# Performance work log

Hardware: AMD Instinct MI355X
Metric: run time of the kernel (lower is better)

## Reference

```python
"""Two-layer hybrid streaming encoder trunk, one inference step serving two request groups that share all weights.

Each layer:
  x += W_out( concat[ RG-LRU group (512), short gated conv group (256), chunked spatial-gating MLP group (256) ] )
       where all groups read slices of ONE combined input projection of RMSNorm(x)
  x += CrossAttn_4heads( RMSNorm(x), memory K/V )
  x += ConvFFN( RMSNorm(x) )   (gated MLP, causal depthwise conv width 3 on the gate branch)
Final RMSNorm.

Inputs:
  x_prompt (BATCH, SEQ, D_MODEL), x_sample (DEC_BATCH, DEC_SEQ, D_MODEL), mem_prompt (BATCH, 256, D_MODEL)
  cache_mem_k, cache_mem_v (DEPTH, DEC_BATCH, 256, 4, 256)
  state_conv_a (DEPTH, DEC_BATCH, 3, 512)     last 3 pre-conv rows of the RG-LRU branch
  state_h_a    (DEPTH, DEC_BATCH, 512)        RG-LRU hidden state
  state_conv_b (DEPTH, DEC_BATCH, 2, 256)     last 2 rows of C*(W_in x) of the short-conv mixer
  state_conv_ffn (DEPTH, DEC_BATCH, 2, D_FF)  last 2 up-projected gate rows of the ConvFFN
  followed by the weights.
Output tuple:
  (y_prompt (BATCH, SEQ, D_MODEL), y_sample (DEC_BATCH, DEC_SEQ, D_MODEL),
   new_conv_a_prompt (DEPTH, BATCH, 3, 512), new_h_a_prompt (DEPTH, BATCH, 512),
   new_conv_b_prompt (DEPTH, BATCH, 2, 256), new_conv_ffn_prompt (DEPTH, BATCH, 2, D_FF),
   new_mem_k_prompt, new_mem_v_prompt (DEPTH, BATCH, 256, 4, 256),
   new_conv_a_sample (DEPTH, DEC_BATCH, 3, 512), new_h_a_sample (DEPTH, DEC_BATCH, 512),
   new_conv_b_sample (DEPTH, DEC_BATCH, 2, 256), new_conv_ffn_sample (DEPTH, DEC_BATCH, 2, D_FF),
   new_v_chunk_sample (DEPTH, DEC_BATCH, DEC_SEQ, 256))
"""
import jax, jax.numpy as jnp
from jax import lax

D_MODEL = 1024
BATCH = 8
SEQ = 4096
DEPTH = 2
DEC_BATCH = 8
DEC_SEQ = 32

D_MIX = D_MODEL
A_WIDTH = D_MIX // 2
A_HEADS = 8
A_HD = A_WIDTH // A_HEADS
A_CONV = 4
RG_C = 8.0
B_WIDTH = D_MIX // 4
B_CONV = 3
C_WIDTH = D_MIX // 4
C_HEADS = 4
C_HD = C_WIDTH // C_HEADS
MLP_CHUNK = 128
N_MEM = 256
X_HEADS = 4
X_HD = D_MODEL // X_HEADS
D_FF = ((8 * D_MODEL // 3 + 127) // 128) * 128
FFN_CONV = 3
EPS = 1e-6
IN_COLS = 2 * A_WIDTH + 3 * B_WIDTH + 2 * C_WIDTH
SPLITS = (A_WIDTH, 2 * A_WIDTH, 2 * A_WIDTH + B_WIDTH, 2 * A_WIDTH + 2 * B_WIDTH,
          2 * A_WIDTH + 3 * B_WIDTH, 2 * A_WIDTH + 3 * B_WIDTH + C_WIDTH)


def rms_norm(x, g):
    x32 = x.astype(jnp.float32)
    y = x32 * lax.rsqrt(jnp.mean(x32 * x32, axis=-1, keepdims=True) + EPS)
    return (y * g.astype(jnp.float32)).astype(x.dtype)


def group_rms_norm(x, g):
    bsz, t, _ = x.shape
    xg = x.reshape(bsz, t, C_HEADS, C_HD).astype(jnp.float32)
    y = xg * lax.rsqrt(jnp.mean(xg * xg, axis=-1, keepdims=True) + EPS)
    return (y.reshape(bsz, t, C_WIDTH) * g.astype(jnp.float32)).astype(x.dtype)


def causal_dwconv(x, prev, w):
    width = w.shape[0]
    t = x.shape[1]
    xp = jnp.concatenate([prev.astype(x.dtype), x], axis=1)
    y = xp[:, 0:t] * w[0]
    for k in range(1, width):
        y = y + xp[:, k:k + t] * w[k]
    return y, xp[:, t:]


def rg_lru(x, h0, w_r, b_r, w_i, b_i, lam):
    bsz, t, _ = x.shape
    f32 = jnp.float32
    x32 = x.astype(f32)
    xh = x32.reshape(bsz, t, A_HEADS, A_HD)
    r = jax.nn.sigmoid(jnp.einsum('bthi,hij->bthj', xh, w_r.astype(f32)).reshape(bsz, t, A_WIDTH) + b_r.astype(f32))
    gi = jax.nn.sigmoid(jnp.einsum('bthi,hij->bthj', xh, w_i.astype(f32)).reshape(bsz, t, A_WIDTH) + b_i.astype(f32))
    log_a = -RG_C * r * jax.nn.softplus(-lam.astype(f32))
    a = jnp.exp(log_a)
    b = jnp.sqrt(-jnp.expm1(2.0 * log_a)) * (gi * x32)
    b = b.at[:, 0].add(a[:, 0] * h0.astype(f32))

    def combine(left, right):
        a_l, b_l = left
        a_r, b_rr = right
        return a_l * a_r, a_r * b_l + b_rr

    _, h = lax.associative_scan(combine, (a, b), axis=1)
    return h.astype(x.dtype), h[:, -1].astype(x.dtype)


def chunk_spatial_gate(u, v, w_s, b_s):
    bsz, t, _ = v.shape
    L = min(t, MLP_CHUNK)
    n = t // L
    mask = jnp.tril(jnp.ones((L, L), dtype=bool))
    w = jnp.where(mask, w_s[:, :L, :L], 0)
    vc = v.reshape(bsz, n, L, C_HEADS, C_HD)
    bias = jnp.transpose(b_s[:, :L])[None, None, :, :, None]
    mixed = jnp.einsum('hts,bnshc->bnthc', w, vc) + bias
    return u * mixed.reshape(bsz, t, C_WIDTH)


def memory_kv(mem, w_k, w_v):
    bsz, m, _ = mem.shape
    k = (mem @ w_k).reshape(bsz, m, X_HEADS, X_HD)
    v = (mem @ w_v).reshape(bsz, m, X_HEADS, X_HD)
    return k, v


def cross_attend(xn, k, v, w_q, w_o):
    bsz, t, _ = xn.shape
    f32 = jnp.float32
    q = (xn @ w_q).reshape(bsz, t, X_HEADS, X_HD)
    s = jnp.einsum('bthd,bmhd->bhtm', q.astype(f32), k.astype(f32)) * (X_HD ** -0.5)
    p = jax.nn.softmax(s, axis=-1)
    o = jnp.einsum('bhtm,bmhd->bthd', p, v.astype(f32)).astype(xn.dtype)
    return o.reshape(bsz, t, D_MODEL) @ w_o


def trunk_layer(x, mem_k, mem_v, conv_a_prev, h_prev, conv_b_prev, ffn_prev, lp):
    xn = rms_norm(x, lp['g_mix'])
    z = xn @ lp['w_in']
    xa, ga, xb, gb, gc, uc, vc = jnp.split(z, SPLITS, axis=-1)
    xa, conv_a_new = causal_dwconv(xa, conv_a_prev, lp['conv_a_w'])
    xa = xa + lp['conv_a_b']
    ha, h_new = rg_lru(xa, h_prev, lp['w_rg'], lp['b_rg'], lp['w_ig'], lp['b_ig'], lp['lam'])
    y_a = jax.nn.gelu(ga) * ha
    zb, conv_b_new = causal_dwconv(gc * xb, conv_b_prev, lp['conv_b_w'])
    y_b = gb * zb
    uc = jax.nn.gelu(uc)
    vc = group_rms_norm(jax.nn.gelu(vc), lp['g_v'])
    y_c = chunk_spatial_gate(uc, vc, lp['w_s'], lp['b_s'])
    x = x + jnp.concatenate([y_a, y_b, y_c], axis=-1) @ lp['w_out']
    x = x + cross_attend(rms_norm(x, lp['g_x']), mem_k, mem_v, lp['w_q'], lp['w_o'])
    gu = rms_norm(x, lp['g_ffn']) @ lp['w_up']
    g, u = jnp.split(gu, 2, axis=-1)
    g, ffn_new = causal_dwconv(g, ffn_prev, lp['conv_f_w'])
    x = x + (jax.nn.silu(g) * u) @ lp['w_down']
    return x, conv_a_new, h_new, conv_b_new, ffn_new, vc


def setup_inputs(seed: int = 0) -> dict:
    key = jax.random.key(seed)
    ks = iter(jax.random.split(key, 40))

    def nrm(shape, scale):
        return jax.random.normal(next(ks), shape, jnp.float32) * scale

    def gain(shape):
        return 1.0 + nrm(shape, 0.05)

    u = jax.random.uniform(next(ks), (DEPTH, A_WIDTH), jnp.float32, minval=0.9, maxval=0.999)
    a_base = u ** (1.0 / RG_C)
    lam = jnp.log(a_base) - jnp.log1p(-a_base)
    return {
        "x_prompt": nrm((BATCH, SEQ, D_MODEL), 1.0),
        "x_sample": nrm((DEC_BATCH, DEC_SEQ, D_MODEL), 1.0),
        "mem_prompt": nrm((BATCH, N_MEM, D_MODEL), 1.0),
        "cache_mem_k": nrm((DEPTH, DEC_BATCH, N_MEM, X_HEADS, X_HD), 1.0),
        "cache_mem_v": nrm((DEPTH, DEC_BATCH, N_MEM, X_HEADS, X_HD), 1.0),
        "state_conv_a": nrm((DEPTH, DEC_BATCH, A_CONV - 1, A_WIDTH), 1.0),
        "state_h_a": nrm((DEPTH, DEC_BATCH, A_WIDTH), 0.5),
        "state_conv_b": nrm((DEPTH, DEC_BATCH, B_CONV - 1, B_WIDTH), 1.0),
        "state_conv_ffn": nrm((DEPTH, DEC_BATCH, FFN_CONV - 1, D_FF), 1.0),
        "g_mix": gain((DEPTH, D_MODEL)),
        "w_in": nrm((DEPTH, D_MODEL, IN_COLS), D_MODEL ** -0.5),
        "conv_a_w": nrm((DEPTH, A_CONV, A_WIDTH), A_CONV ** -0.5),
        "conv_a_b": nrm((DEPTH, A_WIDTH), 0.02),
        "w_rg": nrm((DEPTH, A_HEADS, A_HD, A_HD), A_HD ** -0.5),
        "b_rg": nrm((DEPTH, A_WIDTH), 0.02),
        "w_ig": nrm((DEPTH, A_HEADS, A_HD, A_HD), A_HD ** -0.5),
        "b_ig": nrm((DEPTH, A_WIDTH), 0.02),
        "lam": lam,
        "conv_b_w": nrm((DEPTH, B_CONV, B_WIDTH), B_CONV ** -0.5),
        "g_v": gain((DEPTH, C_WIDTH)),
        "w_s": nrm((DEPTH, C_HEADS, MLP_CHUNK, MLP_CHUNK), 0.5 * MLP_CHUNK ** -0.5),
        "b_s": 1.0 + nrm((DEPTH, C_HEADS, MLP_CHUNK), 0.1),
        "w_out": nrm((DEPTH, D_MIX, D_MODEL), D_MIX ** -0.5),
        "g_x": gain((DEPTH, D_MODEL)),
        "w_q": nrm((DEPTH, D_MODEL, D_MODEL), D_MODEL ** -0.5),
        "w_k": nrm((DEPTH, D_MODEL, D_MODEL), D_MODEL ** -0.5),
        "w_v": nrm((DEPTH, D_MODEL, D_MODEL), D_MODEL ** -0.5),
        "w_o": nrm((DEPTH, D_MODEL, D_MODEL), D_MODEL ** -0.5),
        "g_ffn": gain((DEPTH, D_MODEL)),
        "w_up": nrm((DEPTH, D_MODEL, 2 * D_FF), D_MODEL ** -0.5),
        "conv_f_w": nrm((DEPTH, FFN_CONV, D_FF), FFN_CONV ** -0.5),
        "w_down": nrm((DEPTH, D_FF, D_MODEL), D_FF ** -0.5),
        "g_final": gain((D_MODEL,)),
    }


def reference(x_prompt, x_sample, mem_prompt, cache_mem_k, cache_mem_v, state_conv_a, state_h_a,
              state_conv_b, state_conv_ffn, g_mix, w_in, conv_a_w, conv_a_b, w_rg, b_rg, w_ig, b_ig,
              lam, conv_b_w, g_v, w_s, b_s, w_out, g_x, w_q, w_k, w_v, w_o, g_ffn, w_up, conv_f_w,
              w_down, g_final):
    bp = x_prompt.shape[0]
    xp, xs = x_prompt, x_sample
    p_ca, p_h, p_cb, p_cf, p_mk, p_mv = [], [], [], [], [], []
    s_ca, s_h, s_cb, s_cf, s_vc = [], [], [], [], []
    for l in range(DEPTH):
        lp = dict(g_mix=g_mix[l], w_in=w_in[l], conv_a_w=conv_a_w[l], conv_a_b=conv_a_b[l],
                  w_rg=w_rg[l], b_rg=b_rg[l], w_ig=w_ig[l], b_ig=b_ig[l], lam=lam[l],
                  conv_b_w=conv_b_w[l], g_v=g_v[l], w_s=w_s[l], b_s=b_s[l], w_out=w_out[l],
                  g_x=g_x[l], w_q=w_q[l], w_o=w_o[l], g_ffn=g_ffn[l], w_up=w_up[l],
                  conv_f_w=conv_f_w[l], w_down=w_down[l])
        mk, mv = memory_kv(mem_prompt, w_k[l], w_v[l])
        dt = xp.dtype
        xp, ca, hh, cb, cf, _ = trunk_layer(
            xp, mk, mv,
            jnp.zeros((bp, A_CONV - 1, A_WIDTH), dt), jnp.zeros((bp, A_WIDTH), dt),
            jnp.zeros((bp, B_CONV - 1, B_WIDTH), dt), jnp.zeros((bp, FFN_CONV - 1, D_FF), dt), lp)
        p_ca.append(ca); p_h.append(hh); p_cb.append(cb); p_cf.append(cf); p_mk.append(mk); p_mv.append(mv)
        xs, ca2, hh2, cb2, cf2, vc2 = trunk_layer(
            xs, cache_mem_k[l], cache_mem_v[l], state_conv_a[l], state_h_a[l],
            state_conv_b[l], state_conv_ffn[l], lp)
        s_ca.append(ca2); s_h.append(hh2); s_cb.append(cb2); s_cf.append(cf2); s_vc.append(vc2)
    y_prompt = rms_norm(xp, g_final)
    y_sample = rms_norm(xs, g_final)
    return (y_prompt, y_sample,
            jnp.stack(p_ca), jnp.stack(p_h), jnp.stack(p_cb), jnp.stack(p_cf), jnp.stack(p_mk), jnp.stack(p_mv),
            jnp.stack(s_ca), jnp.stack(s_h), jnp.stack(s_cb), jnp.stack(s_cf), jnp.stack(s_vc))
```

## Files before the change

### kernel.hip

```cpp
#include <hip/hip_runtime.h>
#include <hip/hip_cooperative_groups.h>
#include <cstdio>
#include <cstdint>
namespace cg = cooperative_groups;
#ifndef PROBE
#define PROBE 0
#endif

#define LAS __attribute__((address_space(3)))
typedef unsigned short bf16_t;
typedef short bf16x8 __attribute__((ext_vector_type(8)));
typedef float f32x4 __attribute__((ext_vector_type(4)));
typedef float f32x2 __attribute__((ext_vector_type(2)));
typedef unsigned u32x4 __attribute__((ext_vector_type(4)));
typedef unsigned u32x2 __attribute__((ext_vector_type(2)));

constexpr int D = 1024, BP = 8, SEQ = 4096, BS = 8, TS = 32, DEPTH = 2;
constexpr int MP = BP * SEQ, MS = BS * TS, MT = MP + MS;
constexpr int INC = 2304, DFF = 2816, NMEM = 256, AW = 512, BW = 256, CW = 256;
constexpr int Z_XA = 0, Z_GA = 512, Z_XB = 1024, Z_GB = 1280, Z_GC = 1536, Z_UC = 1792, Z_VC = 2048;
constexpr float EPS = 1e-6f;
constexpr int NWAVES = 8, NTHREADS = 512;

constexpr size_t O_YP = 0, O_YS = O_YP + (size_t)MP * D, O_CAP = O_YS + (size_t)MS * D, O_HAP = O_CAP + DEPTH * BP * 3 * AW,
                 O_CBP = O_HAP + DEPTH * BP * AW, O_CFP = O_CBP + DEPTH * BP * 2 * BW, O_MKP = O_CFP + DEPTH * BP * 2 * DFF,
                 O_MVP = O_MKP + (size_t)DEPTH * BP * NMEM * D, O_CAS = O_MVP + (size_t)DEPTH * BP * NMEM * D, O_HAS = O_CAS + DEPTH * BS * 3 * AW,
                 O_CBS = O_HAS + DEPTH * BS * AW, O_CFS = O_CBS + DEPTH * BS * 2 * BW, O_VCS = O_CFS + DEPTH * BS * 2 * DFF,
                 O_END = O_VCS + DEPTH * BS * TS * CW;

constexpr size_t MiB = 1u << 20;
constexpr size_t WS_WIN = 0, WS_WOUT = 5 * MiB, WS_WQ = 7 * MiB, WS_WK = 9 * MiB, WS_WV = 11 * MiB, WS_WO = 13 * MiB, WS_WUP = 15 * MiB, WS_WDN = 26 * MiB;
constexpr size_t WS_MEMB = 32 * MiB, WS_KBP = 36 * MiB, WS_VTP = 40 * MiB, WS_KBS = 44 * MiB, WS_VTS = 48 * MiB, WS_WST = 52 * MiB, WS_GT = WS_WST + 131072, WS_AGG = 53 * MiB, WS_SS = 54 * MiB + 256 * 1024, WS_BAR = 55 * MiB + 512 * 1024;
constexpr size_t WS_XN = 56 * MiB, WS_BIG = 121 * MiB;
constexpr size_t B_Z = WS_BIG, B_HLOC = WS_BIG + 146 * MiB, B_PCUM = WS_BIG + 211 * MiB, B_Y = WS_BIG + 276 * MiB;
constexpr size_t B_Q = WS_BIG, B_P = WS_BIG + 65 * MiB, B_O = WS_BIG + 130 * MiB, B_PS = WS_BIG + 195 * MiB;
constexpr size_t B_GU = WS_BIG;
constexpr size_t B_GUS = WS_BIG + 200 * MiB;
constexpr size_t B_SBG = WS_BIG + 204 * MiB, B_SBU = WS_BIG + 207 * MiB, B_SBL = WS_BIG + 210 * MiB;
constexpr size_t WS_END = WS_BIG + (size_t)MT * 2 * DFF * 2;
constexpr size_t WS_SSP = 476 * MiB;
static_assert(WS_END <= WS_SSP && WS_SSP + (size_t)7 * MT * 64 <= 512 * MiB, "workspace");
static_assert(WS_XN + (size_t)MT * D * 2 <= WS_BIG, "xn");
constexpr size_t WSEL1 = 480 * MiB, KSEL1 = 418 * MiB;
static_assert(WS_WDN + (size_t)D * DFF * 2 + WSEL1 <= 512 * MiB && WS_KBS + KSEL1 >= WS_BIG + 341 * MiB && WS_GT + 131072 + KSEL1 <= WS_SSP, "second buffer set");

constexpr int LDS_RING = 131072, LDS_EX = LDS_RING, LDS_MISC = LDS_EX + 8192, LDS_BYTES = 147456;

enum { I_XP = 0, I_XS, I_MEM, I_CK, I_CV, I_SCA, I_SHA, I_SCB, I_SCF, I_GMIX, I_WIN, I_CAW, I_CAB, I_WRG, I_BRG, I_WIG, I_BIG, I_LAM, I_CBW, I_GV, I_WS, I_BSS,
       I_WOUT, I_GX, I_WQ, I_WK, I_WV, I_WO, I_GFFN, I_WUP, I_CFW, I_WDN, I_GFIN, N_IN };

struct Args { const float* in[N_IN]; float* out; unsigned char* ws; };

__device__ __forceinline__ unsigned f2bf(float f) { unsigned u = __builtin_bit_cast(unsigned, f); return (u + 0x7fffu + ((u >> 16) & 1u)) >> 16; }
__device__ __forceinline__ unsigned pk2(float lo, float hi) { return f2bf(lo) | (f2bf(hi) << 16); }
__device__ __forceinline__ float bf2f(unsigned v) { return __builtin_bit_cast(float, v << 16); }
__device__ __forceinline__ float bflo(unsigned w) { return __builtin_bit_cast(float, w << 16); }
__device__ __forceinline__ float bfhi(unsigned w) { return __builtin_bit_cast(float, w & 0xffff0000u); }
__device__ __forceinline__ unsigned cvt_pk_bf16(float lo, float hi) { unsigned r; asm volatile("v_cvt_pk_bf16_f32 %0, %1, %2" : "=v"(r) : "v"(lo), "v"(hi)); return r; }
__device__ __forceinline__ float fexp(float x) { return __builtin_amdgcn_exp2f(x * 1.4426950408889634f); }
__device__ __forceinline__ float sigm(float x) { return __builtin_amdgcn_rcpf(1.0f + fexp(-x)); }
__device__ __forceinline__ float gelu_t(float x) { const float u = 0.7978845608028654f * (x + 0.044715f * x * x * x); return x * sigm(2.0f * u); }
__device__ __forceinline__ float silu(float x) { return x * sigm(x); }
__device__ __forceinline__ float shx(float v, int m, int lane) { return __builtin_bit_cast(float, __builtin_amdgcn_ds_bpermute((lane ^ m) << 2, __builtin_bit_cast(int, v))); }
__device__ __forceinline__ float wave_sum(float v, int lane) {
#pragma unroll
    for (int o = 1; o < 64; o <<= 1) v += shx(v, o, lane);
    return v;
}
#define LDS_WAIT() asm volatile("s_waitcnt lgkmcnt(0)" ::: "memory")
__device__ __forceinline__ float ss_rstd(f32x4 p) { return 1.0f / sqrtf(((p[0] + p[1]) + (p[2] + p[3])) * (1.f / 1024.f) + 1e-6f); }
__device__ __forceinline__ int opaque_tid(int wave_s) { int l; asm volatile("v_mbcnt_lo_u32_b32 %0, -1, 0\n\tv_mbcnt_hi_u32_b32 %0, -1, %0" : "=v"(l)); return wave_s * 64 + l; }

namespace pg8 {
constexpr int BM = 256, BK = 64, HALF = 128, HTB = HALF * BK * 2, NXCD = 8, WGM = 8;
__device__ __forceinline__ int lds_byte(int r, int c) { const int st = (r >> 4) * 2 + (c >> 5), rr = r & 15, cc = c & 31, ob = rr * 64 + cc * 2; return st * 1024 + (ob ^ (((ob >> 9) & 1) << 5)); }
// ... 361 lines not shown
        if ((++sp & 255u) == 0u) { if (xb_ld(&bar[XB_TMO])) break; if (sp > XB_SPIN_CAP) { atomicAdd(&bar[XB_TMO], 1u); break; } }
    }
    nloc = mine > 0u ? mine : 1u; nx = cnt > 0u ? cnt : 1u;
}
__device__ __forceinline__ void xcd_barrier(const XcdBarrier& b) {
    asm volatile("s_waitcnt vmcnt(0)" ::: "memory");
    __syncthreads();
    if (threadIdx.x == 0) {
        unsigned* bar = b.bar;
        __builtin_amdgcn_s_waitcnt(0);
        unsigned nloc = b.st[0], nx = b.st[1];
        if (nloc == 0u) { xcd_barrier_complete(bar, b.x, nloc, nx); b.st[0] = nloc; b.st[1] = nx; }
        const unsigned old = xb_add(&bar[XB_XSUB(b.x)], 1u);
        const unsigned gen = old / nloc;
        if (old + 1u == (gen + 1u) * nloc) {
            __builtin_amdgcn_fence(__ATOMIC_RELEASE, "agent");
            asm volatile("s_waitcnt vmcnt(0)" ::: "memory");
            const unsigned og = xb_add(&bar[XB_TOP], 1u);
            const unsigned tg = og / nx;
            if (og + 1u == (tg + 1u) * nx) xb_add(&bar[XB_TOPGEN], 1u);
            else XB_SPIN(xb_ld(&bar[XB_TOPGEN]) == tg, bar);
            __builtin_amdgcn_fence(__ATOMIC_ACQUIRE, "agent");
            xb_add(&bar[XB_XGEN(b.x)], 1u);
            asm volatile("s_waitcnt vmcnt(0)" ::: "memory");
        } else {
            XB_SPIN(xb_ld(&bar[XB_XGEN(b.x)]) == gen, bar);
            __builtin_amdgcn_fence(__ATOMIC_ACQUIRE, "agent");
            asm volatile("s_waitcnt vmcnt(0)" ::: "memory");
        }
    }
    __syncthreads();
}

__device__ __forceinline__ void transpose_item(const float* W, int K, int N, bf16_t* WT, LAS float* scr, int item, int lane, const float* gain = nullptr, int gu = 0) {
    const int nblk = N / 32, kb = item / nblk, nb = item % nblk, k0 = 64 * kb, n0 = 32 * nb;
    {
        f32x4 v[8];
#pragma unroll
        for (int i = 0; i < 8; ++i) v[i] = *(const f32x4*)(W + (size_t)(k0 + (lane >> 3) + 8 * i) * N + n0 + (lane & 7) * 4);
#pragma unroll
        for (int i = 0; i < 8; ++i) { const int kk = (lane >> 3) + 8 * i; f32x4 w = v[i]; if (gain) w = w * gain[k0 + kk];
            LAS float* d = scr + kk * 33 + (lane & 7) * 4; d[0] = w[0]; d[1] = w[1]; d[2] = w[2]; d[3] = w[3]; }
    }
    LDS_WAIT();
    const int c = lane & 7;
#pragma unroll
    for (int j = 0; j < 4; ++j) { const int n = (lane >> 3) + 8 * j; const LAS float* s = scr + (8 * c) * 33 + n;
        u32x4 o; o.x = pk2(s[0 * 33], s[1 * 33]); o.y = pk2(s[2 * 33], s[3 * 33]); o.z = pk2(s[4 * 33], s[5 * 33]); o.w = pk2(s[6 * 33], s[7 * 33]);
        int drow = n0 + n; if (gu) { const int up = drow >= gu, f = up ? drow - gu : drow; drow = ((f >> 7) << 8) + (up << 7) + (f & 127); }
        *(u32x4*)(WT + (size_t)drow * K + k0 + 8 * c) = o; }
    LDS_WAIT();
}

__device__ __forceinline__ void first_rows(const float* Xp, const float* Xs, bf16_t* XNo, float* ss, int gw, int NGW, int lane) {
    for (int m0 = gw; m0 < MT; m0 += 2 * NGW) {
        const int m1 = m0 + NGW; const bool two = m1 < MT; const int mb = two ? m1 : m0;
        const f32x4* xa = (const f32x4*)(m0 < MP ? Xp + (size_t)m0 * D : Xs + (size_t)(m0 - MP) * D) + lane;
        const f32x4* xb = (const f32x4*)(mb < MP ? Xp + (size_t)mb * D : Xs + (size_t)(mb - MP) * D) + lane;
        f32x4 va[4], vb[4]; float sa = 0.f, sb = 0.f;
#pragma unroll
        for (int j = 0; j < 4; ++j) { va[j] = xa[64 * j]; vb[j] = xb[64 * j]; }
#pragma unroll
        for (int j = 0; j < 4; ++j) { sa += (va[j].x * va[j].x + va[j].y * va[j].y) + (va[j].z * va[j].z + va[j].w * va[j].w); sb += (vb[j].x * vb[j].x + vb[j].y * vb[j].y) + (vb[j].z * vb[j].z + vb[j].w * vb[j].w); }
        sa = wave_sum(sa, lane); sb = wave_sum(sb, lane);
        if (lane < 4) { ss[(size_t)m0 * 4 + lane] = lane == 0 ? sa : 0.f; if (two) ss[(size_t)m1 * 4 + lane] = lane == 0 ? sb : 0.f; }
        u32x2* oa = (u32x2*)(XNo + (size_t)m0 * D) + lane; u32x2* ob = (u32x2*)(XNo + (size_t)mb * D) + lane;
#pragma unroll
        for (int j = 0; j < 4; ++j) { u32x2 w; w.x = pk2(va[j].x, va[j].y); w.y = pk2(va[j].z, va[j].w); oa[64 * j] = w; if (two) { w.x = pk2(vb[j].x, vb[j].y); w.y = pk2(vb[j].z, vb[j].w); ob[64 * j] = w; } }
    }
}

typedef __attribute__((address_space(4))) const unsigned char* kptr_t;
typedef const float* cfp_t; typedef float* fp_t; typedef unsigned char* ucp_t;
#define INP(k) (*(const __attribute__((address_space(4))) cfp_t*)(kp + 8 * (k)))
#define X out
#define WIN_T ((bf16_t*)(ws + WS_WIN + wsel))
#define WOUT_T ((bf16_t*)(ws + WS_WOUT + wsel))
#define WQ_T ((bf16_t*)(ws + WS_WQ + wsel))
#define WK_T ((bf16_t*)(ws + WS_WK + wsel))
#define WV_T ((bf16_t*)(ws + WS_WV + wsel))
#define WO_T ((bf16_t*)(ws + WS_WO + wsel))
#define WUP_T ((bf16_t*)(ws + WS_WUP + wsel))
#define WDN_T ((bf16_t*)(ws + WS_WDN + wsel))
#define MEMB ((bf16_t*)(ws + WS_MEMB))
#define KBP ((bf16_t*)(ws + WS_KBP))
#define VTP ((bf16_t*)(ws + WS_VTP))
#define KBS ((bf16_t*)(ws + WS_KBS + ksel))
#define VTS ((bf16_t*)(ws + WS_VTS + ksel))
#define WST ((bf16_t*)(ws + WS_WST + ksel))
#define AGG ((float*)(ws + WS_AGG))
#define SSQ(i) ((float*)(ws + WS_SSP) + (size_t)(i) * MT * 4)
#define GT_R ((bf16_t*)(ws + WS_GT + ksel))
#define GT_I ((bf16_t*)(ws + WS_GT + 65536 + ksel))
#define XN ((bf16_t*)(ws + WS_XN))
#define gZ ((bf16_t*)(ws + B_Z))
#define HLOC ((float*)(ws + B_HLOC))
#define PCUM ((float*)(ws + B_PCUM))
#define gY ((bf16_t*)(ws + B_Y))
#define gQ ((bf16_t*)(ws + B_Q))
#define gP ((bf16_t*)(ws + B_P))
#define gO ((bf16_t*)(ws + B_O))
#define PS ((bf16_t*)(ws + B_PS))
#define GU ((bf16_t*)(ws + B_GU))
#define GUS ((bf16_t*)(ws + B_GUS))
#define SBG ((float*)(ws + B_SBG))
#define SBU ((float*)(ws + B_SBU))
#define SBL ((float*)(ws + B_SBL))
__device__ __forceinline__ void convert_layer(kptr_t kp, unsigned char* ws, LAS unsigned char* lds, const int l, const int part, const int nparts, const int gw, const int NGW, const int gt, const int NGT, const int lane, const int wave) {
            const size_t wsel = (size_t)(l & 1) * WSEL1, ksel = (size_t)(l & 1) * KSEL1;
            LAS float* scr = (LAS float*)(lds + wave * 16384);
            const float* w_in = INP(I_WIN) + (size_t)l * D * INC; const float* w_out = INP(I_WOUT) + (size_t)l * D * D; const float* w_q = INP(I_WQ) + (size_t)l * D * D;
            const float* w_k = INP(I_WK) + (size_t)l * D * D; const float* w_v = INP(I_WV) + (size_t)l * D * D; const float* w_o = INP(I_WO) + (size_t)l * D * D;
            const float* w_up = INP(I_WUP) + (size_t)l * D * 2 * DFF; const float* w_dn = INP(I_WDN) + (size_t)l * DFF * D; const float* c_v = INP(I_CV) + (size_t)l * BS * NMEM * D;
            constexpr int T_IN = 16 * (INC / 32), T_SQ = 16 * 32, T_UP = 16 * (2 * DFF / 32), T_DN = (DFF / 64) * 32, T_CV = 32 * 32;
            constexpr int T_G = 16;
            constexpr int NIT = T_IN + 5 * T_SQ + T_UP + T_DN + T_CV + 2 * T_G;
            for (int it = (NIT * part) / nparts + gw; it < (NIT * (part + 1)) / nparts; it += NGW) {
                int r = it;
                if (r < T_IN) { transpose_item(w_in, D, INC, WIN_T, scr, r, lane, INP(I_GMIX) + l * D); continue; } r -= T_IN;
                if (r < T_SQ) { transpose_item(w_out, D, D, WOUT_T, scr, r, lane); continue; } r -= T_SQ;
                if (r < T_SQ) { transpose_item(w_q, D, D, WQ_T, scr, r, lane, INP(I_GX) + l * D); continue; } r -= T_SQ;
                if (r < T_SQ) { transpose_item(w_k, D, D, WK_T, scr, r, lane); continue; } r -= T_SQ;
                if (r < T_SQ) { transpose_item(w_v, D, D, WV_T, scr, r, lane); continue; } r -= T_SQ;
                if (r < T_SQ) { transpose_item(w_o, D, D, WO_T, scr, r, lane); continue; } r -= T_SQ;
// ... 24 lines not shown
    float* const out = *(const __attribute__((address_space(4))) fp_t*)(kp + 8 * N_IN); unsigned char* const ws = *(const __attribute__((address_space(4))) ucp_t*)(kp + 8 * N_IN + 8); (void)out; (void)ws
    {
        LANE_STATE();
        if (bid == 0) for (int i = tid; i < XCD_BAR_WORDS; i += NTHREADS) __hip_atomic_store((unsigned*)(ws + WS_BAR) + i, 0u, __ATOMIC_RELAXED, __HIP_MEMORY_SCOPE_AGENT);
        if (tid < 32) ((LAS unsigned*)(lds + LDS_MISC))[tid] = 0u;
        __threadfence();
        grid.sync();
        if (tid == 0) (void)xb_add((unsigned*)(ws + WS_BAR) + XB_XCNT(xb_xcc_id()), 1u);
    }
#define GRID_SYNC() do { kptr_t kp_ = (kptr_t)__builtin_amdgcn_kernarg_segment_ptr(); asm volatile("" : "+s"(kp_)); \
        XcdBarrier b_; b_.bar = (unsigned*)(*(const __attribute__((address_space(4))) ucp_t*)(kp_ + 8 * N_IN + 8) + WS_BAR); b_.x = xb_xcc_id(); b_.st = (volatile LAS unsigned*)(lds + LDS_MISC); \
        xcd_barrier(b_); if (PROBE == 3) xcd_barrier(b_); } while (0)

    for (int l = 0; l < DEPTH; ++l) {
        const size_t wsel = (size_t)(l & 1) * WSEL1, ksel = (size_t)(l & 1) * KSEL1;
        if (l == 0)
        for (int dup0 = 0; dup0 < ((PROBE == 1 || PROBE == 5) ? 2 : 1); ++dup0) {
        {
            LANE_STATE();
            convert_layer(kp, ws, lds, l, 0, 1, gw, NGW, gt, NGT, lane, wave);
            if (l == 0) first_rows(INP(I_XP), INP(I_XS), XN, SSQ(0), gw, NGW, lane);
        }
        GRID_SYNC();
        }
        {
            LANE_STATE();
            KVSched S; S.G = G; S.c = bid >= 160 ? bid - 160 : -1; S.ws = (const char*)ws; S.wsel = wsel;
            pg8::Gemm g{(const bf16_t*)nullptr, (const bf16_t*)nullptr, D, D, D};
            pg8::EpiKV E{out + O_MKP + (size_t)l * BP * NMEM * D, out + O_MVP + (size_t)l * BP * NMEM * D, KBP, VTP};
            pg8::gemm_phase<pg8::EpiKV, KVSched, true>(lds, g, S, E, wave_s);
        }
#define GEMM_BF16(s_) do { const int s = (s_); pg8::GSched S; pg8::Gemm g; pg8::EpiBf16 E; E.scale = 1.f; E.ss = nullptr; E.smp = 0; \
        if (s == 0) { S.init(MT / 256, INC / 256, G, bid); S.aPm = (size_t)256 * D * 2; S.bPn = (size_t)256 * D * 2; g = pg8::Gemm{XN, WIN_T, D, D, D}; E.O = gZ; E.ldc = INC; E.ss = SSQ(3 * l); } \
        else if (s == 1) { S.init(MT / 256, D / 256, G, bid); S.aPm = (size_t)256 * D * 2; S.bPn = (size_t)256 * D * 2; g = pg8::Gemm{XN, WQ_T, D, D, D}; E.O = gQ; E.ldc = D; E.scale = 0.0625f; E.ss = SSQ(3 * l + 1); } \
        else if (s == 2) { S.init(MP / 256, 4, G, bid); S.aPm = (size_t)256 * D * 2; S.aPn = 512; S.bPn = (size_t)256 * 2048 * 2; S.bPm = 512; S.bShift = 4; g = pg8::Gemm{gP, VTP, D, 2048, 256}; E.O = gO; E.ldc = D; } \
        else { S.init(1, 32, G, (bid + G - 64) % G); S.mode = 2; g = pg8::Gemm{PS, VTS, 8192, 2048, 256}; E.O = gO + (size_t)MP * D; E.ldc = D; E.smp = 1; } \
        pg8::gemm_phase<pg8::EpiBf16, pg8::GSched, true>(lds, g, S, E, wave_s); } while (0)
#define GEMM_RES(s_) do { const int s = (s_); pg8::GSched S; S.init(MT / 256, D / 256, G, bid); pg8::Gemm g; \
        if (s == 0) { g = pg8::Gemm{gY, WOUT_T, D, D, D}; S.aPm = (size_t)256 * D * 2; } \
        else if (s == 1) { g = pg8::Gemm{gO, WO_T, D, D, D}; S.aPm = (size_t)256 * D * 2; } \
        else { g = pg8::Gemm{GU, WDN_T, DFF, DFF, DFF}; S.aPm = (size_t)256 * DFF * 2; } \
        S.bPn = (size_t)256 * g.ldb * 2; \
        pg8::EpiResid E{XN, SSQ(3 * l + 1 + s)}; \
        pg8::gemm_phase<pg8::EpiResid, pg8::GSched, true>(lds, g, S, E, wave_s); } while (0)

        for (int rep = 0; rep < 13; ++rep) { if (rep == 4 || rep == 9 || rep == 11) continue;
          const int ndup = ((PROBE == 1 && (rep == 1 || rep == 2)) || (PROBE == 4 && rep == 1) || (PROBE == 6 && rep == 2)) ? 2 : ((PROBE == 2 && (rep == 0 || rep == 5 || rep == 6 || rep == 7 || rep == 10)) ? 2 : 1);
          for (int dup = 0; dup < ndup; ++dup) {
            if (rep == 0 || rep == 5 || rep == 7) {
                LANE_STATE();
                const int s0 = rep == 0 ? 0 : (rep == 5 ? 1 : 2), ns = rep == 7 ? 2 : 1;
                for (int q = 0; q < ns; ++q) GEMM_BF16(s0 + q);
                if (rep == 5 && l + 1 < DEPTH) { LANE_STATE(); if (bid >= 4) convert_layer(kp, ws, lds, l + 1, 1, 3, gw - 4 * NWAVES, NGW - 4 * NWAVES, gt - 4 * NTHREADS, NGT - 4 * NTHREADS, lane, wave); }
            } else if (rep == 10) {
                LANE_STATE();
                pg8::GSched S; S.init(MT / 256, 2 * DFF / 256, G, bid); S.aPm = (size_t)256 * D * 2; S.bPn = (size_t)256 * D * 2;
                const pg8::Gemm g{XN, WUP_T, D, D, D};
                const pg8::EpiAct E{GU, INP(I_SCF) + (size_t)l * BS * 2 * DFF, out + O_CFS + (size_t)l * BS * 2 * DFF, SBG, SBU, SBL, INP(I_CFW) + (size_t)l * 3 * DFF, SSQ(3 * l + 2)};
                pg8::gemm_phase<pg8::EpiAct, pg8::GSched, true>(lds, g, S, E, wave_s);
            } else if (rep == 1) {
                LANE_STATE();
                {
                    LAS bf16_t* vT = (LAS bf16_t*)lds;
                    constexpr int VP = 136;
                    const float* gvp = INP(I_GV) + l * CW; const float* bsp = INP(I_BSS) + l * 4 * 128;
                    for (int un = (bid + G / 2) % G; un < 8 + 256; un += G) {
                        int rowbase, nrows, sb = -1;
                        if (un < 8) { sb = un; rowbase = MP + un * TS; nrows = TS; } else { rowbase = (un - 8) * 128; nrows = 128; }
                        {
                            const int rl = tid >> 5, cgp = tid & 31;
                            f32x4 g0 = *(const f32x4*)(gvp + cgp * 8), g1 = *(const f32x4*)(gvp + cgp * 8 + 4);
                            for (int p = 0; p < nrows / 16; ++p) {
                                const int r = p * 16 + rl;
                                const u32x4 raw = *(const u32x4*)(gZ + (size_t)(rowbase + r) * INC + Z_VC + cgp * 8);
                                float v[8] = {bflo(raw.x), bfhi(raw.x), bflo(raw.y), bfhi(raw.y), bflo(raw.z), bfhi(raw.z), bflo(raw.w), bfhi(raw.w)};
                                float ss = 0.f;
#pragma unroll
                                for (int k = 0; k < 8; ++k) { v[k] = gelu_t(v[k]); ss += v[k] * v[k]; }
                                ss += shx(ss, 1, lane); ss += shx(ss, 2, lane); ss += shx(ss, 4, lane);
                                const float rstd = 1.0f / sqrtf(ss * (1.f / 64.f) + EPS);
                                const float gg[8] = {g0.x, g0.y, g0.z, g0.w, g1.x, g1.y, g1.z, g1.w};
#pragma unroll
                                for (int k = 0; k < 8; ++k) { v[k] = v[k] * rstd * gg[k]; vT[(cgp * 8 + k) * VP + r] = (bf16_t)f2bf(v[k]); }
                                if (sb >= 0) { float* vo = out + O_VCS + ((size_t)(l * BS + sb) * TS + r) * CW + cgp * 8;
                                    *(f32x4*)vo = (f32x4){v[0], v[1], v[2], v[3]}; *(f32x4*)(vo + 4) = (f32x4){v[4], v[5], v[6], v[7]}; }
                            }
                        }
                        __syncthreads();
                        {
// ... 132 lines not shown
                        int b, ch, rowbase, nrows; const bool smp = un < 8;
                        if (smp) { b = un; ch = 0; rowbase = MP + b * TS; nrows = TS; } else { const int v = un - 8; b = v >> 5; ch = v & 31; rowbase = b * SEQ + ch * 128; nrows = 128; }
                        {
                            const int c = tid, hd = c >> 6, ln = c & 63; float carry = 0.f;
                            if (smp) carry = INP(I_SHA)[(size_t)(l * BS + b) * AW + c];
                            else { const float* ag = AGG + (size_t)(64 + (b << 8) + (hd << 5)) * 128 + ln; for (int k = 0; k < ch; ++k) carry = ag[(size_t)k * 128] * carry + ag[(size_t)k * 128 + 64]; }
                            cr[c] = carry;
                        }
                        __syncthreads();
                        const int c0 = (tid & 63) * 8, rsub = tid >> 6;
                        const f32x4 ca = *(const LAS f32x4*)(cr + c0), cb = *(const LAS f32x4*)(cr + c0 + 4);
                        for (int p = 0; p < nrows / 8; ++p) {
                            const int rloc = p * 8 + rsub; const size_t row = (size_t)(rowbase + rloc);
                            const f32x4 h0 = *(const f32x4*)(HLOC + row * AW + c0), h1 = *(const f32x4*)(HLOC + row * AW + c0 + 4), p0 = *(const f32x4*)(PCUM + row * AW + c0), p1 = *(const f32x4*)(PCUM + row * AW + c0 + 4);
                            const u32x4 gq = *(const u32x4*)(gZ + row * INC + Z_GA + c0);
                            const f32x4 a0 = h0 + p0 * ca, a1 = h1 + p1 * cb;
                            u32x4 w; w.x = pk2(gelu_t(bflo(gq.x)) * a0[0], gelu_t(bfhi(gq.x)) * a0[1]); w.y = pk2(gelu_t(bflo(gq.y)) * a0[2], gelu_t(bfhi(gq.y)) * a0[3]);
                            w.z = pk2(gelu_t(bflo(gq.z)) * a1[0], gelu_t(bfhi(gq.z)) * a1[1]); w.w = pk2(gelu_t(bflo(gq.w)) * a1[2], gelu_t(bfhi(gq.w)) * a1[3]);
                            *(u32x4*)(gY + row * D + c0) = w;
                            if ((smp || ch == 31) && rloc == nrows - 1) { float* o = out + (smp ? O_HAS : O_HAP) + (size_t)(l * 8 + b) * AW + c0; *(f32x4*)o = a0; *(f32x4*)(o + 4) = a1; }
                        }
                        if ((smp || ch == 31) && tid < 192) {
                            const int k = tid >> 6; const u32x4 xq = *(const u32x4*)(gZ + (size_t)(rowbase + nrows - 3 + k) * INC + Z_XA + c0);
                            float* o = out + (smp ? O_CAS : O_CAP) + ((size_t)(l * 8 + b) * 3 + k) * AW + c0;
                            *(f32x4*)o = (f32x4){bflo(xq.x), bfhi(xq.x), bflo(xq.y), bfhi(xq.y)}; *(f32x4*)(o + 4) = (f32x4){bflo(xq.z), bfhi(xq.z), bflo(xq.w), bfhi(xq.w)};
                        }
                        __syncthreads();
                    }
                }
            } else if (rep == 3 || rep == 8 || rep == 12) {
                LANE_STATE();
                if (rep == 12) {
                    const float* cfw = INP(I_CFW) + (size_t)l * 3 * DFF;
                    pg8::GSched S0; S0.init(MT / 256, D / 256, G, bid); pg8::Unit u0;
                    for (int i = 0; S0.next(i, u0); ++i) {
                        const int pm = u0.pm; if (pm >= 128 || tid >= DFF / 8) continue;
                        const int c0 = tid * 8, b = pm >> 4;
                        float w0[8], w1[8], w2[8], p2[8], p1[8], g0[8], g1[8], u0_[8], u1_[8];
#pragma unroll
                        for (int k = 0; k < 8; ++k) { w0[k] = cfw[c0 + k]; w1[k] = cfw[DFF + c0 + k]; w2[k] = cfw[2 * DFF + c0 + k]; p2[k] = 0.f; p1[k] = 0.f; }
                        if ((pm & 15) != 0) {
#pragma unroll
                            for (int k = 0; k < 8; ++k) { p2[k] = SBL[((size_t)(pm - 1) * 2 + 0) * DFF + c0 + k]; p1[k] = SBL[((size_t)(pm - 1) * 2 + 1) * DFF + c0 + k]; } }
#pragma unroll
                        for (int k = 0; k < 8; ++k) { g0[k] = SBG[((size_t)pm * 2 + 0) * DFF + c0 + k]; g1[k] = SBG[((size_t)pm * 2 + 1) * DFF + c0 + k]; u0_[k] = SBU[((size_t)pm * 2 + 0) * DFF + c0 + k]; u1_[k] = SBU[((size_t)pm * 2 + 1) * DFF + c0 + k]; }
                        float ha[8], hb[8];
#pragma unroll
                        for (int k = 0; k < 8; ++k) { ha[k] = silu(w0[k] * p2[k] + w1[k] * p1[k] + w2[k] * g0[k]) * u0_[k]; hb[k] = silu(w0[k] * p1[k] + w1[k] * g0[k] + w2[k] * g1[k]) * u1_[k]; }
                        u32x4 w; w.x = pk2(ha[0], ha[1]); w.y = pk2(ha[2], ha[3]); w.z = pk2(ha[4], ha[5]); w.w = pk2(ha[6], ha[7]);
                        *(u32x4*)(GU + (size_t)(pm * 256) * DFF + c0) = w;
                        w.x = pk2(hb[0], hb[1]); w.y = pk2(hb[2], hb[3]); w.z = pk2(hb[4], hb[5]); w.w = pk2(hb[6], hb[7]);
                        *(u32x4*)(GU + (size_t)(pm * 256 + 1) * DFF + c0) = w;
                        if ((pm & 15) == 15 && u0.pn == 0) { float* o = out + O_CFP + ((size_t)(l * 8 + b) * 2) * DFF + c0;
#pragma unroll
                            for (int k = 0; k < 8; ++k) { o[k] = SBL[((size_t)pm * 2 + 0) * DFF + c0 + k]; o[DFF + k] = SBL[((size_t)pm * 2 + 1) * DFF + c0 + k]; } }
                    }
                    asm volatile("s_waitcnt vmcnt(0)" ::: "memory"); __syncthreads();
                }
                GEMM_RES(rep == 3 ? 0 : (rep == 8 ? 1 : 2));
                if (rep != 12 && l + 1 < DEPTH) { LANE_STATE(); if (bid >= 4) convert_layer(kp, ws, lds, l + 1, rep == 3 ? 0 : 2, 3, gw - 4 * NWAVES, NGW - 4 * NWAVES, gt - 4 * NTHREADS, NGT - 4 * NTHREADS, lane, wave); }
            } else if (rep == 6) {
                LANE_STATE();
                for (int sub = 0; sub < 2; ++sub) {
                    pg8::GSched S; pg8::Gemm g; pg8::EpiSoftmax E;
                    if (sub == 0) { S.init(MP / 256, 4, G, bid); S.aPm = (size_t)256 * D * 2; S.aPn = 512; S.bPn = 512; S.bPm = (size_t)256 * D * 2; S.bShift = 4; g = pg8::Gemm{gQ, KBP, D, D, 256}; E.O = gP; E.ldc = D; E.smp = 0; }
                    else { S.init(1, 32, G, (bid + G - 64) % G); S.mode = 1; g = pg8::Gemm{gQ + (size_t)MP * D, KBS, D, D, 256}; E.O = PS; E.ldc = 8192; E.smp = 1; }
                    pg8::gemm_phase<pg8::EpiSoftmax, pg8::GSched, true>(lds, g, S, E, wave_s);
                }
            }
            GRID_SYNC();
          }
        }
    }
    {
        LANE_STATE();
        const float* gain = INP(I_GFIN);
        f32x4 gv[4];
#pragma unroll
        for (int j = 0; j < 4; ++j) gv[j] = ((const f32x4*)gain)[lane + 64 * j];
        for (int m0 = gw; m0 < MT; m0 += 2 * NGW) {
            const int m1 = m0 + NGW; const bool two = m1 < MT; const int mb = two ? m1 : m0;
            const u32x2* xa = (const u32x2*)(XN + (size_t)m0 * D) + lane; const u32x2* xb = (const u32x2*)(XN + (size_t)mb * D) + lane;
            u32x2 pa[4], pb[4];
#pragma unroll
            for (int j = 0; j < 4; ++j) { pa[j] = xa[64 * j]; pb[j] = xb[64 * j]; }
            const float ra = ss_rstd(*(const f32x4*)(SSQ(6) + (size_t)m0 * 4)), rb = ss_rstd(*(const f32x4*)(SSQ(6) + (size_t)mb * 4));
            f32x4* ya = (f32x4*)(out + (size_t)m0 * D) + lane; f32x4* yb = (f32x4*)(out + (size_t)mb * D) + lane;
#pragma unroll
            for (int j = 0; j < 4; ++j) { ya[64 * j] = (f32x4){bflo(pa[j].x), bfhi(pa[j].x), bflo(pa[j].y), bfhi(pa[j].y)} * ra * gv[j]; if (two) yb[64 * j] = (f32x4){bflo(pb[j].x), bfhi(pb[j].x), bflo(pb[j].y), bfhi(pb[j].y)} * rb * gv[j]; }
        }
    }
}

extern "C" void kernel_launch(void* const* d_in, const int* in_sizes, int n_in, void* d_out, int out_size, void* d_ws, size_t ws_size, hipStream_t stream) {
    static int grid = 0;
    if (grid == 0) {
        if (n_in != N_IN || (size_t)out_size != O_END || ws_size < WS_END) { fprintf(stderr, "kernel_launch: unexpected sizes n_in %d out %d ws %zu (need %zu)\n", n_in, out_size, ws_size, (size_t)WS_END); grid = -1; return; }
        int dev = 0, cus = 0, per_cu = 0;
        (void)hipGetDevice(&dev); (void)hipDeviceGetAttribute(&cus, hipDeviceAttributeMultiprocessorCount, dev);
        if (hipFuncSetAttribute((const void*)trunk_fwd, hipFuncAttributeMaxDynamicSharedMemorySize, LDS_BYTES) != hipSuccess) { fprintf(stderr, "kernel_launch: hipFuncSetAttribute failed\n"); grid = -1; return; }
        if (hipOccupancyMaxActiveBlocksPerMultiprocessor(&per_cu, (const void*)trunk_fwd, NTHREADS, LDS_BYTES) != hipSuccess || per_cu < 1) { fprintf(stderr, "kernel_launch: occupancy query gave %d\n", per_cu); per_cu = 1; }
        (void)hipGetLastError();
        grid = cus * 1;
        if (grid != 256) fprintf(stderr, "kernel_launch: note: %d CUs\n", grid);
    }
    if (grid < 0) return;
    Args a{};
    for (int i = 0; i < N_IN; ++i) a.in[i] = (const float*)d_in[i];
    a.out = (float*)d_out; a.ws = (unsigned char*)d_ws;
    void* kargs[] = {&a};
    hipError_t e = hipLaunchCooperativeKernel((const void*)trunk_fwd, dim3(grid), dim3(NTHREADS), kargs, LDS_BYTES, stream);
    if (e != hipSuccess) fprintf(stderr, "kernel_launch: cooperative launch failed: %s (grid %d)\n", hipGetErrorString(e), grid);
}
```

Before: 2.802 ms.

## Split sample-row GEMMs into small-tile path spread across the whole grid

The 256 sample rows were previously appended to the prompt rows in the 256x256-tile GEMMs, which adds an extra, poorly balanced row-tile to each projection. They are now handled by a dedicated small 64x64-tile GEMM (sgemm2) spread over all blocks. It computes the RMS norm inline for the Q projection and writes per-tile partial sums of squares for the residual GEMMs, which a later phase reduces. The aim is to shorten the tail of each GEMM phase. In exchange it adds extra barriers, a second reduction step and the inline norm computation in the final output.

Result: faster. 2.647 ms (-5.5%).

```diff
diff --git a/kernel.hip b/kernel.hip
--- a/kernel.hip
+++ b/kernel.hip
@@ -41,6 +41,8 @@
 constexpr size_t WS_SSP = 476 * MiB;
 static_assert(WS_END <= WS_SSP && WS_SSP + (size_t)7 * MT * 64 <= 512 * MiB, "workspace");
 static_assert(WS_XN + (size_t)MT * D * 2 <= WS_BIG, "xn");
+constexpr size_t WS_SSS = WS_SSP + (((size_t)7 * MT * 16 + 4095) / 4096) * 4096;
+static_assert(WS_SSS + 7 * 256 * 32 * 4 <= 480 * MiB, "sss");
 constexpr size_t WSEL1 = 480 * MiB, KSEL1 = 418 * MiB;
 static_assert(WS_WDN + (size_t)D * DFF * 2 + WSEL1 <= 512 * MiB && WS_KBS + KSEL1 >= WS_BIG + 341 * MiB && WS_GT + 131072 + KSEL1 <= WS_SSP, "second buffer set");
 
@@ -468,6 +470,68 @@
     __syncthreads();
 }
 
+
+struct SG2 { const bf16_t* A; const bf16_t* Bt; int lda, ldb, K, N; bf16_t* O; int ldc; float scale; int mode; float* ssp; };
+__device__ __forceinline__ float sq8(bf16x8 a) { float q = 0.f;
+#pragma unroll
+    for (int i = 0; i < 8; ++i) { const float f = bf2f((unsigned)(unsigned short)a[i]); q += f * f; } return q; }
+__device__ __forceinline__ void sgemm2(LAS unsigned char* lds, const SG2 g, int ubase, int G, int wave, int tid) {
+    const int lane = tid & 63, fr = lane & 15, fq = lane >> 4, rt = wave & 3, ch = wave >> 2;
+    const int nunits = (g.N / 64) * 4, nsl = g.K / 64;
+    int R, C; pg8::stage_rc(tid * 16, R, C);
+    const unsigned offA = (unsigned)(R * g.lda + C) * 2u, offB = (unsigned)(R * g.ldb + C) * 2u;
+    const int aoff = pg8::lds_byte(rt * 16 + fr, fq * 8), boff = pg8::lds_byte(ch * 32 + fr, fq * 8);
+    for (int un = ubase; un >= 0 && un < nunits; un += G) {
+        const int cgp = un >> 2, rg = un & 3;
+        const char* gA = (const char*)(g.A + (size_t)rg * 64 * g.lda) + offA; const char* gB = (const char*)(g.Bt + (size_t)cgp * 64 * g.ldb) + offB;
+#define SG2_STAGE(sl) do { LAS unsigned char* d_ = lds + ((sl) & 3) * 16384 + wave * 1024; \
+        __builtin_amdgcn_global_load_lds((const unsigned*)(gA + (size_t)(sl) * 128), (LAS unsigned*)d_, 16, 0, 0); \
+        __builtin_amdgcn_global_load_lds((const unsigned*)(gB + (size_t)(sl) * 128), (LAS unsigned*)(d_ + 8192), 16, 0, 0); } while (0)
+        asm volatile("s_waitcnt vmcnt(0)" ::: "memory");
+        SG2_STAGE(0); SG2_STAGE(1);
+        f32x4 acc[2] = {(f32x4){0.f, 0.f, 0.f, 0.f}, (f32x4){0.f, 0.f, 0.f, 0.f}}; float q = 0.f;
+        for (int sl = 0; sl < nsl; ++sl) {
+            if (sl + 1 < nsl) asm volatile("s_waitcnt vmcnt(2)" ::: "memory"); else asm volatile("s_waitcnt vmcnt(0)" ::: "memory");
+            __builtin_amdgcn_s_barrier(); asm volatile("" ::: "memory");
+            if (sl + 2 < nsl) SG2_STAGE(sl + 2);
+            LAS unsigned char* b_ = lds + (sl & 3) * 16384;
+#pragma unroll
+            for (int ks = 0; ks < 2; ++ks) {
+                const bf16x8 a = *(const LAS bf16x8*)(b_ + aoff + ks * 1024);
+#pragma unroll
+                for (int c = 0; c < 2; ++c) { const bf16x8 b = *(const LAS bf16x8*)(b_ + 8192 + boff + c * 2048 + ks * 1024);
+                    acc[c] = __builtin_amdgcn_mfma_f32_16x16x32_bf16(b, a, acc[c], 0, 0, 0); }
+                if (g.mode == 1) q += sq8(a);
+            }
+        }
+#undef SG2_STAGE
+        const int row = rg * 64 + rt * 16 + fr, col = cgp * 64 + ch * 32 + fq * 4;
+        bf16_t* op = g.O + (size_t)row * g.ldc + col;
+        if (g.mode == 1) {
+            q += shx(q, 16, lane); q += shx(q, 32, lane);
+            const float sc = g.scale / sqrtf(q * (1.f / 1024.f) + EPS);
+#pragma unroll
+            for (int c = 0; c < 2; ++c) { const f32x4 v = acc[c] * sc; u32x2 w; w.x = cvt_pk_bf16(v[0], v[1]); w.y = cvt_pk_bf16(v[2], v[3]); *(u32x2*)(op + c * 16) = w; }
+        } else {
+            const u32x2 p0 = *(const u32x2*)op, p1 = *(const u32x2*)(op + 16); float qq = 0.f;
+            { const float v0 = bflo(p0.x) + acc[0][0], v1 = bfhi(p0.x) + acc[0][1], v2 = bflo(p0.y) + acc[0][2], v3 = bfhi(p0.y) + acc[0][3];
+              u32x2 w; w.x = cvt_pk_bf16(v0, v1); w.y = cvt_pk_bf16(v2, v3); *(u32x2*)op = w; qq += (v0 * v0 + v1 * v1) + (v2 * v2 + v3 * v3); }
+            { const float v0 = bflo(p1.x) + acc[1][0], v1 = bfhi(p1.x) + acc[1][1], v2 = bflo(p1.y) + acc[1][2], v3 = bfhi(p1.y) + acc[1][3];
+              u32x2 w; w.x = cvt_pk_bf16(v0, v1); w.y = cvt_pk_bf16(v2, v3); *(u32x2*)(op + 16) = w; qq += (v0 * v0 + v1 * v1) + (v2 * v2 + v3 * v3); }
+            qq += shx(qq, 16, lane); qq += shx(qq, 32, lane);
+            if (fq == 0) g.ssp[row * 32 + cgp * 2 + ch] = qq;
+        }
+        asm volatile("s_waitcnt vmcnt(0) lgkmcnt(0)" ::: "memory"); __builtin_amdgcn_s_barrier(); asm volatile("" ::: "memory");
+    }
+}
+__device__ __forceinline__ void sample_ss_reduce(const float* sss, float* ssq, int tid) {
+    if (tid < 256) { const f32x4* p = (const f32x4*)(sss + tid * 32); float t = 0.f;
+#pragma unroll
+        for (int i = 0; i < 8; ++i) { const f32x4 v = p[i]; t += (v[0] + v[1]) + (v[2] + v[3]); }
+        *(f32x4*)(ssq + (size_t)(MP + tid) * 4) = (f32x4){t, 0.f, 0.f, 0.f}; }
+    asm volatile("s_waitcnt vmcnt(0)" ::: "memory"); __syncthreads();
+}
+
 __device__ __forceinline__ void transpose_item(const float* W, int K, int N, bf16_t* WT, LAS float* scr, int item, int lane, const float* gain = nullptr, int gu = 0) {
     const int nblk = N / 32, kb = item / nblk, nb = item % nblk, k0 = 64 * kb, n0 = 32 * nb;
     {
@@ -526,6 +590,7 @@
 #define WST ((bf16_t*)(ws + WS_WST + ksel))
 #define AGG ((float*)(ws + WS_AGG))
 #define SSQ(i) ((float*)(ws + WS_SSP) + (size_t)(i) * MT * 4)
+#define SSS(i) ((float*)(ws + WS_SSS) + (size_t)(i) * 256 * 32)
 #define GT_R ((bf16_t*)(ws + WS_GT + ksel))
 #define GT_I ((bf16_t*)(ws + WS_GT + 65536 + ksel))
 #define XN ((bf16_t*)(ws + WS_XN))
@@ -616,11 +681,11 @@
         }
 #define GEMM_BF16(s_) do { const int s = (s_); pg8::GSched S; pg8::Gemm g; pg8::EpiBf16 E; E.scale = 1.f; E.ss = nullptr; E.smp = 0; \
         if (s == 0) { S.init(MT / 256, INC / 256, G, bid); S.aPm = (size_t)256 * D * 2; S.bPn = (size_t)256 * D * 2; g = pg8::Gemm{XN, WIN_T, D, D, D}; E.O = gZ; E.ldc = INC; E.ss = SSQ(3 * l); } \
-        else if (s == 1) { S.init(MT / 256, D / 256, G, bid); S.aPm = (size_t)256 * D * 2; S.bPn = (size_t)256 * D * 2; g = pg8::Gemm{XN, WQ_T, D, D, D}; E.O = gQ; E.ldc = D; E.scale = 0.0625f; E.ss = SSQ(3 * l + 1); } \
+        else if (s == 1) { S.init(MP / 256, D / 256, G, bid); S.aPm = (size_t)256 * D * 2; S.bPn = (size_t)256 * D * 2; g = pg8::Gemm{XN, WQ_T, D, D, D}; E.O = gQ; E.ldc = D; E.scale = 0.0625f; E.ss = SSQ(3 * l + 1); } \
         else if (s == 2) { S.init(MP / 256, 4, G, bid); S.aPm = (size_t)256 * D * 2; S.aPn = 512; S.bPn = (size_t)256 * 2048 * 2; S.bPm = 512; S.bShift = 4; g = pg8::Gemm{gP, VTP, D, 2048, 256}; E.O = gO; E.ldc = D; } \
         else { S.init(1, 32, G, (bid + G - 64) % G); S.mode = 2; g = pg8::Gemm{PS, VTS, 8192, 2048, 256}; E.O = gO + (size_t)MP * D; E.ldc = D; E.smp = 1; } \
         pg8::gemm_phase<pg8::EpiBf16, pg8::GSched, true>(lds, g, S, E, wave_s); } while (0)
-#define GEMM_RES(s_) do { const int s = (s_); pg8::GSched S; S.init(MT / 256, D / 256, G, bid); pg8::Gemm g; \
+#define GEMM_RES(s_) do { const int s = (s_); pg8::GSched S; S.init(MP / 256, D / 256, G, bid); pg8::Gemm g; \
         if (s == 0) { g = pg8::Gemm{gY, WOUT_T, D, D, D}; S.aPm = (size_t)256 * D * 2; } \
         else if (s == 1) { g = pg8::Gemm{gO, WO_T, D, D, D}; S.aPm = (size_t)256 * D * 2; } \
         else { g = pg8::Gemm{GU, WDN_T, DFF, DFF, DFF}; S.aPm = (size_t)256 * DFF * 2; } \
@@ -634,11 +699,18 @@
             if (rep == 0 || rep == 5 || rep == 7) {
                 LANE_STATE();
                 const int s0 = rep == 0 ? 0 : (rep == 5 ? 1 : 2), ns = rep == 7 ? 2 : 1;
+                if (rep == 0 && l > 0) {
+                    pg8::GSched S0; S0.init(MT / 256, INC / 256, G, bid); pg8::Unit u0; bool own = false;
+                    for (int i = 0; S0.next(i, u0); ++i) own = own || (u0.pm == 128);
+                    if (own) sample_ss_reduce(SSS(3 * l), SSQ(3 * l), tid);
+                }
                 for (int q = 0; q < ns; ++q) GEMM_BF16(s0 + q);
+                if (rep == 5) { LANE_STATE(); const SG2 sg{XN + (size_t)MP * D, WQ_T, D, D, D, D, gQ + (size_t)MP * D, D, 0.0625f, 1, nullptr}; sgemm2(lds, sg, bid, G, wave, tid); }
                 if (rep == 5 && l + 1 < DEPTH) { LANE_STATE(); if (bid >= 4) convert_layer(kp, ws, lds, l + 1, 1, 3, gw - 4 * NWAVES, NGW - 4 * NWAVES, gt - 4 * NTHREADS, NGT - 4 * NTHREADS, lane, wave); }
             } else if (rep == 10) {
                 LANE_STATE();
                 pg8::GSched S; S.init(MT / 256, 2 * DFF / 256, G, bid); S.aPm = (size_t)256 * D * 2; S.bPn = (size_t)256 * D * 2;
+                { pg8::Unit u0; bool own = false; for (int i = 0; S.next(i, u0); ++i) own = own || (u0.pm == 128); if (own) sample_ss_reduce(SSS(3 * l + 2), SSQ(3 * l + 2), tid); }
                 const pg8::Gemm g{XN, WUP_T, D, D, D};
                 const pg8::EpiAct E{GU, INP(I_SCF) + (size_t)l * BS * 2 * DFF, out + O_CFS + (size_t)l * BS * 2 * DFF, SBG, SBU, SBL, INP(I_CFW) + (size_t)l * 3 * DFF, SSQ(3 * l + 2)};
                 pg8::gemm_phase<pg8::EpiAct, pg8::GSched, true>(lds, g, S, E, wave_s);
@@ -837,7 +909,7 @@
                 LANE_STATE();
                 if (rep == 12) {
                     const float* cfw = INP(I_CFW) + (size_t)l * 3 * DFF;
-                    pg8::GSched S0; S0.init(MT / 256, D / 256, G, bid); pg8::Unit u0;
+                    pg8::GSched S0; S0.init(MP / 256, D / 256, G, bid); pg8::Unit u0;
                     for (int i = 0; S0.next(i, u0); ++i) {
                         const int pm = u0.pm; if (pm >= 128 || tid >= DFF / 8) continue;
                         const int c0 = tid * 8, b = pm >> 4;
@@ -863,6 +935,9 @@
                     asm volatile("s_waitcnt vmcnt(0)" ::: "memory"); __syncthreads();
                 }
                 GEMM_RES(rep == 3 ? 0 : (rep == 8 ? 1 : 2));
+                { LANE_STATE();
+                  const SG2 sg{rep == 12 ? GU + (size_t)MP * DFF : (rep == 3 ? gY : gO) + (size_t)MP * D, rep == 12 ? WDN_T : (rep == 3 ? WOUT_T : WO_T), rep == 12 ? DFF : D, rep == 12 ? DFF : D, rep == 12 ? DFF : D, D, XN + (size_t)MP * D, D, 1.f, 2, SSS(3 * l + (rep == 3 ? 1 : (rep == 8 ? 2 : 3)))};
+                  sgemm2(lds, sg, bid, G, wave, tid); }
                 if (rep != 12 && l + 1 < DEPTH) { LANE_STATE(); if (bid >= 4) convert_layer(kp, ws, lds, l + 1, rep == 3 ? 0 : 2, 3, gw - 4 * NWAVES, NGW - 4 * NWAVES, gt - 4 * NTHREADS, NGT - 4 * NTHREADS, lane, wave); }
             } else if (rep == 6) {
                 LANE_STATE();
@@ -889,7 +964,13 @@
             u32x2 pa[4], pb[4];
 #pragma unroll
             for (int j = 0; j < 4; ++j) { pa[j] = xa[64 * j]; pb[j] = xb[64 * j]; }
-            const float ra = ss_rstd(*(const f32x4*)(SSQ(6) + (size_t)m0 * 4)), rb = ss_rstd(*(const f32x4*)(SSQ(6) + (size_t)mb * 4));
+            float ra, rb;
+            { float qa = 0.f, qb = 0.f;
+#pragma unroll
+              for (int j = 0; j < 4; ++j) { const float a0 = bflo(pa[j].x), a1 = bfhi(pa[j].x), a2 = bflo(pa[j].y), a3 = bfhi(pa[j].y), b0 = bflo(pb[j].x), b1 = bfhi(pb[j].x), b2 = bflo(pb[j].y), b3 = bfhi(pb[j].y);
+                  qa += (a0 * a0 + a1 * a1) + (a2 * a2 + a3 * a3); qb += (b0 * b0 + b1 * b1) + (b2 * b2 + b3 * b3); }
+              if (m0 < MP) ra = ss_rstd(*(const f32x4*)(SSQ(6) + (size_t)m0 * 4)); else ra = 1.0f / sqrtf(wave_sum(qa, lane) * (1.f / D) + EPS);
+              if (mb < MP) rb = ss_rstd(*(const f32x4*)(SSQ(6) + (size_t)mb * 4)); else rb = 1.0f / sqrtf(wave_sum(qb, lane) * (1.f / D) + EPS); }
             f32x4* ya = (f32x4*)(out + (size_t)m0 * D) + lane; f32x4* yb = (f32x4*)(out + (size_t)mb * D) + lane;
 #pragma unroll
             for (int j = 0; j < 4; ++j) { ya[64 * j] = (f32x4){bflo(pa[j].x), bfhi(pa[j].x), bflo(pa[j].y), bfhi(pa[j].y)} * ra * gv[j]; if (two) yb[64 * j] = (f32x4){bflo(pb[j].x), bfhi(pb[j].x), bflo(pb[j].y), bfhi(pb[j].y)} * rb * gv[j]; }
```
